# Optimization experiments

Hardware: AMD Instinct MI355X
Metric: run time of the kernel (lower is better)

## Reference

```python
import math
import jax, jax.numpy as jnp
from jax import lax

D_MODEL = 1024
BATCH = 8
SEQ = 4096
DEPTH = 2

GRID_W = 64
CTX_LEN = 256
N_MOD = 6
EPS = 1e-6

ATT_HEADS = 4
ATT_QK_DIM = 64
ATT_V_DIM = 2 * ATT_QK_DIM
ATT_WIDTH = ATT_HEADS * ATT_V_DIM
QK_COLS = ATT_HEADS * 2 * ATT_QK_DIM
ATT_QBLOCK = 128
ROPE_THETA = 10000.0
ROPE_AXIS_DIM = ATT_QK_DIM // 2

S5_WIDTH = D_MODEL // 4
S5_GROUP = 16
S5_GROUPS = S5_WIDTH // S5_GROUP
S5_STATE = 64

CONV_WIDTH = D_MODEL // 4
CONV_KSIZE = 31

MIX_WIDTH = ATT_WIDTH + S5_WIDTH + CONV_WIDTH
IN_COLS = 2 * QK_COLS + ATT_WIDTH + S5_WIDTH + 2 * CONV_WIDTH

PEER_HEADS = 8
PEER_NKEYS = 128
PEER_EXPERTS = PEER_NKEYS * PEER_NKEYS
PEER_QDIM = 256
PEER_HALF = PEER_QDIM // 2
PEER_TOPK = 16
PEER_CHUNK = 128


F32 = jnp.float32


def rmsnorm(x, g):
    xf = x.astype(F32)
    y = xf * lax.rsqrt(jnp.mean(xf * xf, axis=-1, keepdims=True) + EPS)
    return (y * g.astype(F32)).astype(x.dtype)


def layernorm(x, g, b):
    xf = x.astype(F32)
    mu = jnp.mean(xf, axis=-1, keepdims=True)
    var = jnp.mean(jnp.square(xf - mu), axis=-1, keepdims=True)
    return ((xf - mu) * lax.rsqrt(var + EPS) * g.astype(F32) + b.astype(F32)).astype(x.dtype)


def axial_rope_tables(L):
    rows = L // GRID_W
    row = jnp.broadcast_to(jnp.arange(rows, dtype=F32)[:, None], (rows, GRID_W)).reshape(-1)
    col = jnp.broadcast_to(jnp.arange(GRID_W, dtype=F32)[None, :], (rows, GRID_W)).reshape(-1)
    inv = ROPE_THETA ** (-jnp.arange(0, ROPE_AXIS_DIM, 2, dtype=F32) / ROPE_AXIS_DIM)
    ar = row[:, None] * inv
    ac = col[:, None] * inv
    ang = jnp.concatenate([ar, ar, ac, ac], axis=-1)
    return jnp.cos(ang), jnp.sin(ang)


def apply_axial_rope(x, cos, sin):
    h = ROPE_AXIS_DIM // 2
    r = x[..., :ROPE_AXIS_DIM]
    cc = x[..., ROPE_AXIS_DIM:]
    rot = jnp.concatenate([-r[..., h:], r[..., :h], -cc[..., h:], cc[..., :h]], axis=-1)
    cs = cos[None, :, None, None, :]
    sn = sin[None, :, None, None, :]
    return (x.astype(F32) * cs + rot.astype(F32) * sn).astype(x.dtype)


def split_in(p):
    B, L = p.shape[:2]
    q = p[..., :QK_COLS].reshape(B, L, ATT_HEADS, 2, ATT_QK_DIM)
    k = p[..., QK_COLS:2 * QK_COLS].reshape(B, L, ATT_HEADS, 2, ATT_QK_DIM)
    off = 2 * QK_COLS
    v = p[..., off:off + ATT_WIDTH].reshape(B, L, ATT_HEADS, ATT_V_DIM)
    off = off + ATT_WIDTH
    u = p[..., off:off + S5_WIDTH]
    z = p[..., off + S5_WIDTH:]
    return q, k, v, u, z


def _diff_attend(qb, k, v, lam):
    s = jnp.einsum('bqhmd,bkhmd->bhmqk', qb, k, preferred_element_type=F32) * (1.0 / math.sqrt(ATT_QK_DIM))
    p = jax.nn.softmax(s, axis=-1)
    a = p[:, :, 0] - lam * p[:, :, 1]
    return jnp.einsum('bhqk,bkhe->bqhe', a.astype(v.dtype), v)


def diff_attention(q_lat, k_lat, v_lat, q_ctx, k_ctx, v_ctx, lam, lam_init, subln_g, need_ctx):
    B, L = q_lat.shape[:2]
    k_all = jnp.concatenate([k_ctx, k_lat], axis=1)
    v_all = jnp.concatenate([v_ctx, v_lat], axis=1)
    nb = L // ATT_QBLOCK
    qb = q_lat.reshape(B, nb, ATT_QBLOCK, ATT_HEADS, 2, ATT_QK_DIM).swapaxes(0, 1)
    o = lax.map(lambda q: _diff_attend(q, k_all, v_all, lam), qb)
    o = o.swapaxes(0, 1).reshape(B, L, ATT_HEADS, ATT_V_DIM)
    o_lat = (rmsnorm(o, subln_g) * (1.0 - lam_init)).reshape(B, L, ATT_WIDTH)
    o_ctx = None
    if need_ctx:
        oc = _diff_attend(q_ctx, k_ctx, v_ctx, lam)
        o_ctx = (rmsnorm(oc, subln_g) * (1.0 - lam_init)).reshape(B, q_ctx.shape[1], ATT_WIDTH)
    return o_lat, o_ctx


def _s5_discretize(a_re, a_im, log_dt, b_re, b_im):
    dt = jnp.exp(log_dt)
    mag = jnp.exp(a_re * dt)
    ar = mag * jnp.cos(a_im * dt)
    ai = mag * jnp.sin(a_im * dt)
    xr = ar - 1.0
    den = a_re * a_re + a_im * a_im
    cr = (xr * a_re + ai * a_im) / den
    ci = (ai * a_re - xr * a_im) / den
    bbr = cr[..., None] * b_re - ci[..., None] * b_im
    bbi = cr[..., None] * b_im + ci[..., None] * b_re
    return ar, ai, bbr, bbi


def _s5_combine(e1, e2):
    a1r, a1i, b1r, b1i = e1
    a2r, a2i, b2r, b2i = e2
    ar = a2r * a1r - a2i * a1i
    ai = a2r * a1i + a2i * a1r
    br = a2r * b1r - a2i * b1i + b2r
    bi = a2r * b1i + a2i * b1r + b2i
    return ar, ai, br, bi


def _s5_scan(u, ar, ai, bbr, bbi, h0, reverse):
    L = u.shape[1]
    bu_r = jnp.einsum('blgh,gph->blgp', u, bbr)
    bu_i = jnp.einsum('blgh,gph->blgp', u, bbi)
    if h0 is not None:
        h0r, h0i = h0
        idx = -1 if reverse else 0
        bu_r = bu_r.at[:, idx].add(ar * h0r - ai * h0i)
        bu_i = bu_i.at[:, idx].add(ar * h0i + ai * h0r)
    a_r = jnp.broadcast_to(ar[None, None], (1, L) + ar.shape)
    a_i = jnp.broadcast_to(ai[None, None], (1, L) + ai.shape)
    _, _, hr, hi = lax.associative_scan(_s5_combine, (a_r, a_i, bu_r, bu_i), reverse=reverse, axis=1)
    return hr, hi


def _s5_readout(hr, hi, c_re, c_im):
    return jnp.einsum('blgp,ghp->blgh', hr, c_re) - jnp.einsum('blgp,ghp->blgh', hi, c_im)


def _s5_glu(y, w_glu):
    g = jax.nn.gelu(y)
    return g * jax.nn.sigmoid(g @ w_glu.astype(F32))


def s5_mixer(u_lat, u_ctx, a_re, a_im, log_dt, b_re, b_im, c_re, c_im, d_skip, w_glu, need_ctx):
    B, L, _ = u_lat.shape
    Lc = u_ctx.shape[1]
    ul = u_lat.astype(F32).reshape(B, L, S5_GROUPS, S5_GROUP)
    uc = u_ctx.astype(F32).reshape(B, Lc, S5_GROUPS, S5_GROUP)
    dg = d_skip.astype(F32).reshape(S5_GROUPS, S5_GROUP)
    y_lat = dg * ul
    y_ctx = dg * uc
    for d in range(2):
        rev = d == 1
        ar, ai, bbr, bbi = _s5_discretize(a_re[d].astype(F32), a_im[d].astype(F32), log_dt[d].astype(F32),
                                          b_re[d].astype(F32), b_im[d].astype(F32))
        hcr, hci = _s5_scan(uc, ar, ai, bbr, bbi, None, rev)
        fin = 0 if rev else -1
        hr, hi = _s5_scan(ul, ar, ai, bbr, bbi, (hcr[:, fin], hci[:, fin]), rev)
        cr = c_re[d].astype(F32)
        ci = c_im[d].astype(F32)
        y_lat = y_lat + _s5_readout(hr, hi, cr, ci)
        if need_ctx:
            y_ctx = y_ctx + _s5_readout(hcr, hci, cr, ci)
    out_lat = _s5_glu(y_lat.reshape(B, L, S5_WIDTH), w_glu).astype(u_lat.dtype)
    out_ctx = _s5_glu(y_ctx.reshape(B, Lc, S5_WIDTH), w_glu).astype(u_ctx.dtype) if need_ctx else None
    return out_lat, out_ctx


def conformer_conv(z, w_dw, b_dw, ln_g, ln_b, w_pw, b_pw):
    a, gate = jnp.split(z, 2, axis=-1)
    h = a * jax.nn.sigmoid(gate)
    h = lax.conv_general_dilated(h, w_dw[:, None, :].astype(h.dtype), window_strides=(1,),
                                 padding=[(CONV_KSIZE // 2, CONV_KSIZE // 2)],
                                 dimension_numbers=('NWC', 'WIO', 'NWC'),
                                 feature_group_count=CONV_WIDTH) + b_dw
    h = jax.nn.silu(layernorm(h, ln_g, ln_b))
    return h @ w_pw + b_pw


def peer(h, w_q, subkeys, u_tab, v_tab):
    B, L, D = h.shape
    tok = h.reshape(-1, PEER_CHUNK, D)

    def chunk(xc):
        T = xc.shape[0]
        q = (xc @ w_q).reshape(T, PEER_HEADS, 2, PEER_HALF)
        s = jnp.einsum('thmd,hmnd->thmn', q, subkeys, preferred_element_type=F32)
        sv, si = lax.top_k(s, PEER_TOPK)
        cand = (sv[:, :, 0, :, None] + sv[:, :, 1, None, :]).reshape(T, PEER_HEADS, PEER_TOPK * PEER_TOPK)
        cidx = (si[:, :, 0, :, None] * PEER_NKEYS + si[:, :, 1, None, :]).reshape(T, PEER_HEADS, PEER_TOPK * PEER_TOPK)
        tv, ti = lax.top_k(cand, PEER_TOPK)
        eidx = jnp.take_along_axis(cidx, ti, axis=-1)
        g = jax.nn.softmax(tv, axis=-1)
        u_sel = u_tab[eidx]
        act = jax.nn.gelu(jnp.einsum('td,thkd->thk', xc, u_sel, preferred_element_type=F32))
        w = (g * act).astype(xc.dtype)
        return jnp.einsum('thk,thkd->td', w, v_tab[eidx])

    return lax.map(chunk, tok).reshape(B, L, D)


def setup_inputs(seed: int = 0) -> dict:
    key = jax.random.key(seed)
    ks = iter(jax.random.split(key, 40))

    def nrm(shape, scale):
        return jax.random.normal(next(ks), shape, F32) * scale

    G, P, Hc = S5_GROUPS, S5_STATE, S5_GROUP
    a_im_base = jnp.pi * jnp.arange(P, dtype=F32)
    return {
        'x': nrm((BATCH, SEQ, D_MODEL), 1.0),
        'c': nrm((BATCH, D_MODEL), 1.0),
        'ctx': nrm((BATCH, CTX_LEN, D_MODEL), 1.0),
        'c_ctx': nrm((D_MODEL,), 1.0),
        'w_mod': nrm((DEPTH, D_MODEL, N_MOD * D_MODEL), 0.5 * D_MODEL ** -0.5),
        'b_mod': nrm((DEPTH, N_MOD * D_MODEL), 0.01),
        'g_norm1': 1.0 + nrm((DEPTH, D_MODEL), 0.05),
        'g_norm2': 1.0 + nrm((DEPTH, D_MODEL), 0.05),
        'w_in': nrm((DEPTH, D_MODEL, IN_COLS), D_MODEL ** -0.5),
        'w_out': nrm((DEPTH, MIX_WIDTH, D_MODEL), MIX_WIDTH ** -0.5),
        'attn_lq1': nrm((DEPTH, ATT_QK_DIM), 0.1),
        'attn_lk1': nrm((DEPTH, ATT_QK_DIM), 0.1),
        'attn_lq2': nrm((DEPTH, ATT_QK_DIM), 0.1),
        'attn_lk2': nrm((DEPTH, ATT_QK_DIM), 0.1),
        'attn_subln_g': 1.0 + nrm((DEPTH, ATT_V_DIM), 0.05),
        's5_a_re': -0.5 + nrm((DEPTH, 2, G, P), 0.01),
        's5_a_im': a_im_base + nrm((DEPTH, 2, G, P), 0.01),
        's5_log_dt': jax.random.uniform(next(ks), (DEPTH, 2, G, P), F32, math.log(1e-3), math.log(1e-1)),
        's5_b_re': nrm((DEPTH, 2, G, P, Hc), (2 * Hc) ** -0.5),
        's5_b_im': nrm((DEPTH, 2, G, P, Hc), (2 * Hc) ** -0.5),
        's5_c_re': nrm((DEPTH, 2, G, Hc, P), 0.5),
        's5_c_im': nrm((DEPTH, 2, G, Hc, P), 0.5),
# ... rest of the reference not shown
```

## Files before the change

### kernel.hip

```cpp
#include <hip/hip_runtime.h>
#include <hip/hip_cooperative_groups.h>
#include <cstdio>
#include <cstdint>
namespace cg = cooperative_groups;

typedef unsigned short u16;
typedef __attribute__((ext_vector_type(8))) short bf16x8;
typedef __attribute__((ext_vector_type(4))) float f32x4;
typedef __attribute__((ext_vector_type(16))) float f32x16;
typedef __attribute__((ext_vector_type(2))) __bf16 bf16x2_t;

#define DM 1024
#define NB 8
#define LSEQ 4096
#define LCTX 256
#define SB 4352
#define NT (NB * SB)
#define NTHREADS 256
#define HLD 1088
#define SMEM_BYTES 77824

constexpr size_t SZ_XC = (size_t)NB * LCTX * DM * 4;
constexpr size_t SZ_HBUF = (size_t)NT * HLD * 2;
constexpr size_t SZ_QB = (size_t)NT * 512 * 2;
// ... 476 lines not shown
    for (int j = 0; j < 4; j++) bf0[j] = *(const bf16x8*)(Br + boff + j * 16 * LDT);
    __builtin_amdgcn_sched_barrier(0);
#pragma unroll
    for (int i = 0; i < 2; i++)
#pragma unroll
      for (int j = 0; j < 4; j++) acc[i][j] = __builtin_amdgcn_mfma_f32_16x16x32_bf16(af0[i], bf0[j], acc[i][j], 0, 0, 0);
#pragma unroll
    for (int i = 0; i < 4; i++) af1[i] = *(const bf16x8*)(Ar + aoff + i * 16 * LDT + 32);
#pragma unroll
    for (int j = 0; j < 4; j++) bf1[j] = *(const bf16x8*)(Br + boff + j * 16 * LDT + 32);
    __builtin_amdgcn_sched_barrier(0);
#pragma unroll
    for (int i = 2; i < 4; i++)
#pragma unroll
      for (int j = 0; j < 4; j++) acc[i][j] = __builtin_amdgcn_mfma_f32_16x16x32_bf16(af0[i], bf0[j], acc[i][j], 0, 0, 0);
    *(uint4*)(Aw + (lr)*LDT + lk) = ra0; *(uint4*)(Aw + (32 + lr) * LDT + lk) = ra1;
    *(uint4*)(Aw + (64 + lr) * LDT + lk) = ra2; *(uint4*)(Aw + (96 + lr) * LDT + lk) = ra3;
    *(uint4*)(Bw + (lr)*LDT + lk) = rb0; *(uint4*)(Bw + (32 + lr) * LDT + lk) = rb1;
    *(uint4*)(Bw + (64 + lr) * LDT + lk) = rb2; *(uint4*)(Bw + (96 + lr) * LDT + lk) = rb3;
    __builtin_amdgcn_sched_barrier(0);
#pragma unroll
    for (int i = 0; i < 2; i++)
#pragma unroll
      for (int j = 0; j < 4; j++) acc[i][j] = __builtin_amdgcn_mfma_f32_16x16x32_bf16(af1[i], bf1[j], acc[i][j], 0, 0, 0);
    {
      int k2 = (kt + 2) * 64;
      k2 = (k2 > klast) ? klast : k2;
      gemm_load<AMODE>(A, lda, s5, Bt, ldb, m0, n0, k2, lr, lk, ra0, ra1, ra2, ra3, rb0, rb1, rb2, rb3);
    }
    __builtin_amdgcn_sched_barrier(0);
#pragma unroll
    for (int i = 2; i < 4; i++)
#pragma unroll
      for (int j = 0; j < 4; j++) acc[i][j] = __builtin_amdgcn_mfma_f32_16x16x32_bf16(af1[i], bf1[j], acc[i][j], 0, 0, 0);
    __syncthreads();
  }
}

#define TLD 132
__device__ __forceinline__ void stage_acc(const f32x4 (&acc)[4][4], float* T, int wm, int wn, int lane) {
#pragma unroll
  for (int i = 0; i < 4; i++)
#pragma unroll
    for (int j = 0; j < 4; j++)
#pragma unroll
      for (int r = 0; r < 4; r++) T[(wm * 64 + i * 16 + (lane >> 4) * 4 + r) * TLD + wn * 64 + j * 16 + (lane & 15)] = acc[i][j][r];
}
__device__ __forceinline__ uint4 pack8(const float4& a, const float4& b) {
  return make_uint4(pack2(a.x, a.y), pack2(a.z, a.w), pack2(b.x, b.y), pack2(b.z, b.w));
}

__device__ __forceinline__ void phase_inproj(const Params& p, int l, u16* sm, const Loc& lc) {
  const u16* H = (const u16*)(p.ws + OFF_HBUF);
  const u16* Wt = (const u16*)(p.ws + OFF_WINT) + (size_t)l * 2304 * HLD;
  u16* Qb = (u16*)(p.ws + OFF_QB);
  u16* Kb = (u16*)(p.ws + OFF_KB);
  u16* Vt = (u16*)(p.ws + OFF_VT);
  u16* Ub = (u16*)(p.ws + OFF_UB);
  u16* Zb = (u16*)(p.ws + OFF_ZB);
  const float* ropeC = (const float*)(p.ws + OFF_ROPE);
  const float* ropeS = ropeC + 1024;
  int tid = otid(), lane = tid & 63, w = tid >> 6, wm = w >> 1, wn = w & 1;
  S5Src dummy{};
  const int xq = lc.xq, lb = lc.lb, nl = lc.nl;
  for (int j = lb; j < 68 * 9; j += nl) {
    int mt = (xq >> 1) * 68 + j / 9, nt = (xq & 1) * 9 + j % 9;
    int m0 = mt * 128, n0 = nt * 128;
    if (l == 1 && (m0 % SB) < LCTX && (nt < 4 || nt >= 14)) continue;
    f32x4 acc[4][4];
#pragma unroll
    for (int i = 0; i < 4; i++)
#pragma unroll
      for (int j = 0; j < 4; j++) acc[i][j] = f32x4{0.f, 0.f, 0.f, 0.f};
    gemm_main<0>(H, HLD, dummy, Wt, HLD, DM, m0, n0, acc, sm, sm + 128 * LDT);
#ifdef PROBE_MAINLOOP2
    gemm_main<0>(H, HLD, dummy, Wt, HLD, DM, m0, n0, acc, sm, sm + 128 * LDT);
#pragma unroll
    for (int i = 0; i < 4; i++)
#pragma unroll
      for (int j = 0; j < 4; j++) acc[i][j] *= 0.5f;
#endif
    int b = m0 / SB, s0 = m0 - b * SB;
    bool is_ctx = s0 < LCTX;
    float* T = (float*)sm;
    if (nt >= 8 && nt < 12) {
      int f = lane & 15, qd = lane >> 4;
#pragma unroll
      for (int i = 0; i < 4; i++)
#pragma unroll
        for (int j = 0; j < 4; j++) {
          int dv = wn * 64 + j * 16 + f;
          int tk = wm * 64 + i * 16 + (((qd & 1) << 1) | (qd >> 1)) * 4;
          *(float4*)(T + dv * TLD + tk) = make_float4(acc[i][j][0], acc[i][j][1], acc[i][j][2], acc[i][j][3]);
        }
    } else {
      stage_acc(acc, T, wm, wn, lane);
    }
    __syncthreads();
    if (nt < 8) {
      int head = nt & 3;
      unsigned char* dstb = (unsigned char*)(nt < 4 ? Qb : Kb) + ((size_t)((b * 4 + head) * 2) * SB) * 64;
      float scale = (nt < 4) ? (0.125f * 1.4426950408889634f) : 1.f;
#pragma unroll
      for (int ps = 0; ps < 8; ps++) {
        int idx = ps * 256 + tid;
        int row = idx >> 4, c8 = (idx & 15) * 8;
        int map = c8 >> 6, d0 = c8 & 63;
        int s = s0 + row;
        float4 o0 = *(const float4*)(T + row * TLD + c8), o1 = *(const float4*)(T + row * TLD + c8 + 4);
        if (!is_ctx) {
          int pd = (d0 & 16) ? -16 : 16;
          float sgn = (d0 & 16) ? 1.f : -1.f;
          float4 p0 = *(const float4*)(T + row * TLD + c8 + pd), p1 = *(const float4*)(T + row * TLD + c8 + pd + 4);
          int t = s - LCTX;
          int pos = (d0 < 32) ? (t >> 6) : (t & 63);
          int f0 = d0 & 15;
          float4 c0 = *(const float4*)(ropeC + pos * 16 + f0), c1 = *(const float4*)(ropeC + pos * 16 + f0 + 4);
          float4 s0v = *(const float4*)(ropeS + pos * 16 + f0), s1v = *(const float4*)(ropeS + pos * 16 + f0 + 4);
          o0 = make_float4(o0.x * c0.x + sgn * p0.x * s0v.x, o0.y * c0.y + sgn * p0.y * s0v.y, o0.z * c0.z + sgn * p0.z * s0v.z, o0.w * c0.w + sgn * p0.w * s0v.w);
          o1 = make_float4(o1.x * c1.x + sgn * p1.x * s1v.x, o1.y * c1.y + sgn * p1.y * s1v.y, o1.z * c1.z + sgn * p1.z * s1v.z, o1.w * c1.w + sgn * p1.w * s1v.w);
        }
        o0 = make_float4(o0.x * scale, o0.y * scale, o0.z * scale, o0.w * scale);
        o1 = make_float4(o1.x * scale, o1.y * scale, o1.z * scale, o1.w * scale);
        int q0 = __builtin_amdgcn_cvt_pk_fp8_f32(o0.x, o0.y, 0, false); q0 = __builtin_amdgcn_cvt_pk_fp8_f32(o0.z, o0.w, q0, true);
        int q1 = __builtin_amdgcn_cvt_pk_fp8_f32(o1.x, o1.y, 0, false); q1 = __builtin_amdgcn_cvt_pk_fp8_f32(o1.z, o1.w, q1, true);
        *(uint2*)(dstb + ((size_t)map * SB + s) * 64 + d0) = make_uint2((unsigned)q0, (unsigned)q1);
      }
    } else if (nt < 12) {
      int head = nt - 8;
#pragma unroll
      for (int ps = 0; ps < 8; ps++) {
        int idx = ps * 256 + tid;
        int dv = idx >> 4, t8 = (idx & 15) * 8;
        float4 o0 = *(const float4*)(T + dv * TLD + t8), o1 = *(const float4*)(T + dv * TLD + t8 + 4);
        int q0 = __builtin_amdgcn_cvt_pk_fp8_f32(o0.x, o0.y, 0, false); q0 = __builtin_amdgcn_cvt_pk_fp8_f32(o0.z, o0.w, q0, true);
        int q1 = __builtin_amdgcn_cvt_pk_fp8_f32(o1.x, o1.y, 0, false); q1 = __builtin_amdgcn_cvt_pk_fp8_f32(o1.z, o1.w, q1, true);
        *(uint2*)((unsigned char*)Vt + ((size_t)((b * 4 + head) * 128 + dv)) * SB + s0 + t8) = make_uint2((unsigned)q0, (unsigned)q1);
      }
    } else {
      u16* dst; int ld, cbase;
      if (nt < 14) { dst = Ub; ld = 256; cbase = (nt - 12) * 128; }
      else { dst = Zb; ld = 512; cbase = (nt - 14) * 128; }
#pragma unroll
      for (int ps = 0; ps < 8; ps++) {
        int idx = ps * 256 + tid;
        int row = idx >> 4, c8 = (idx & 15) * 8;
        float4 o0 = *(const float4*)(T + row * TLD + c8), o1 = *(const float4*)(T + row * TLD + c8 + 4);
        *(uint4*)(dst + (size_t)(m0 + row) * ld + cbase + c8) = pack8(o0, o1);
      }
    }
  }
}

__device__ __forceinline__ void phase_s5g(const Params& p, int l, bool lat_only, int g_lo = 0, int g_hi = NT) {
  const u16* Ub = (const u16*)(p.ws + OFF_UB);
  const float* Yf = (const float*)(p.ws + OFF_YF);
  const float* Yb = (const float*)(p.ws + OFF_YB);
  const float* dsk = p.in[22] + (size_t)l * 256;
  u16* G = (u16*)(p.ws + OFF_G);
  int tid = otid();
  int c8 = (tid & 31) * 8;
  float4 d0 = *(const float4*)(dsk + c8), d1 = *(const float4*)(dsk + c8 + 4);
  int rstep = gridDim.x * 8;
  for (int g = g_lo + blockIdx.x * 8 + (tid >> 5); g < g_hi; g += rstep) {
    if (lat_only && (g % SB) < LCTX) continue;
    size_t o = (size_t)g * 256 + c8;
    uint4 u = *(const uint4*)(Ub + o);
    float4 a0 = *(const float4*)(Yf + o), a1 = *(const float4*)(Yf + o + 4);
    float4 b0 = *(const float4*)(Yb + o), b1 = *(const float4*)(Yb + o + 4);
    float y0 = gelu_tanh(d0.x * bflo(u.x) + a0.x + b0.x), y1 = gelu_tanh(d0.y * bfhi(u.x) + a0.y + b0.y);
    float y2 = gelu_tanh(d0.z * bflo(u.y) + a0.z + b0.z), y3 = gelu_tanh(d0.w * bfhi(u.y) + a0.w + b0.w);
    float y4 = gelu_tanh(d1.x * bflo(u.z) + a1.x + b1.x), y5 = gelu_tanh(d1.y * bfhi(u.z) + a1.y + b1.y);
    float y6 = gelu_tanh(d1.z * bflo(u.w) + a1.z + b1.z), y7 = gelu_tanh(d1.w * bfhi(u.w) + a1.w + b1.w);
    *(uint4*)(G + o) = make_uint4(pack2(y0, y1), pack2(y2, y3), pack2(y4, y5), pack2(y6, y7));
  }
}

__device__ __forceinline__ void phase_glu_pw(const Params& p, int l, bool lat_only, u16* sm) {
  u16* H = (u16*)(p.ws + OFF_HBUF);
  S5Src s5{(const u16*)(p.ws + OFF_UB), (const float*)(p.ws + OFF_YF), (const float*)(p.ws + OFF_YB), p.in[22] + (size_t)l * 256};
  const u16* Wg = (const u16*)(p.ws + OFF_WGLUT) + (size_t)l * 65536;
  const u16* Wp = (const u16*)(p.ws + OFF_WPWT) + (size_t)l * 65536;
  const u16* CV = (const u16*)(p.ws + OFF_CVIN);
  const u16* Gb = (const u16*)(p.ws + OFF_G);
  const float* bpw = p.in[29] + (size_t)l * 256;
  int tid = otid(), lane = tid & 63, w = tid >> 6, wm = w >> 1, wn = w & 1;
  int f = lane & 15;
  const int ntiles = (NT / 128) * 4;
  for (int it = blockIdx.x; it < ntiles; it += gridDim.x) {
    int mt = it >> 2, sub = it & 3;
    int m0 = mt * 128;
    int s0 = m0 % SB;
    if (lat_only && s0 < LCTX) continue;
    int n0 = (sub & 1) * 128;
    f32x4 acc[4][4];
#pragma unroll
    for (int i = 0; i < 4; i++)
#pragma unroll
      for (int j = 0; j < 4; j++) acc[i][j] = f32x4{0.f, 0.f, 0.f, 0.f};
    if (sub < 2) {
      gemm_main<0>(Gb, 256, s5, Wg, 256, 256, m0, n0, acc, sm, sm + 128 * LDT);
      float* T = (float*)sm;
      stage_acc(acc, T, wm, wn, lane);
      __syncthreads();
#pragma unroll
      for (int ps = 0; ps < 8; ps++) {
        int idx = ps * 256 + tid;
        int row = idx >> 4, c8 = (idx & 15) * 8;
        int g = m0 + row;
        float4 a0 = *(const float4*)(T + row * TLD + c8), a1 = *(const float4*)(T + row * TLD + c8 + 4);
        uint4 gg = *(const uint4*)(Gb + (size_t)g * 256 + n0 + c8);
        float4 o0 = make_float4(bflo(gg.x) * sigmoidf_(a0.x), bfhi(gg.x) * sigmoidf_(a0.y), bflo(gg.y) * sigmoidf_(a0.z), bfhi(gg.y) * sigmoidf_(a0.w));
        float4 o1 = make_float4(bflo(gg.z) * sigmoidf_(a1.x), bfhi(gg.z) * sigmoidf_(a1.y), bflo(gg.w) * sigmoidf_(a1.z), bfhi(gg.w) * sigmoidf_(a1.w));
        *(uint4*)(H + (size_t)g * HLD + 512 + n0 + c8) = pack8(o0, o1);
      }
    } else {
      gemm_main<0>(CV, 256, s5, Wp, 256, 256, m0, n0, acc, sm, sm + 128 * LDT);
      float* T = (float*)sm;
      stage_acc(acc, T, wm, wn, lane);
      __syncthreads();
#pragma unroll
      for (int ps = 0; ps < 8; ps++) {
        int idx = ps * 256 + tid;
        int row = idx >> 4, c8 = (idx & 15) * 8;
        int g = m0 + row;
        float4 a0 = *(const float4*)(T + row * TLD + c8), a1 = *(const float4*)(T + row * TLD + c8 + 4);
        float4 b0 = *(const float4*)(bpw + n0 + c8), b1 = *(const float4*)(bpw + n0 + c8 + 4);
        float4 o0 = make_float4(a0.x + b0.x, a0.y + b0.y, a0.z + b0.z, a0.w + b0.w);
        float4 o1 = make_float4(a1.x + b1.x, a1.y + b1.y, a1.z + b1.z, a1.w + b1.w);
        *(uint4*)(H + (size_t)g * HLD + 768 + n0 + c8) = pack8(o0, o1);
      }
    }
  }
}

__device__ __forceinline__ void phase_outproj(const Params& p, int l, bool lat_only, u16* sm, const Loc& lc) {
  const u16* H = (const u16*)(p.ws + OFF_HBUF);
  const u16* Wt = (const u16*)(p.ws + OFF_WOUTT) + (size_t)l * 1024 * HLD;
  int tid = otid(), lane = tid & 63, w = tid >> 6, wm = w >> 1, wn = w & 1;
  int f = lane & 15;
  S5Src dummy{};
  const int xq = lc.xq, lb = lc.lb, nl = lc.nl;
  for (int j = lb; j < 68 * 4; j += nl) {
    int mt = (xq >> 1) * 68 + (j >> 2), nt = (xq & 1) * 4 + (j & 3);
    int m0 = mt * 128, n0 = nt * 128;
    if (lat_only && (m0 % SB) < LCTX) continue;
    f32x4 acc[4][4];
#pragma unroll
    for (int i = 0; i < 4; i++)
#pragma unroll
      for (int j = 0; j < 4; j++) acc[i][j] = f32x4{0.f, 0.f, 0.f, 0.f};
    gemm_main<0>(H, HLD, dummy, Wt, HLD, DM, m0, n0, acc, sm, sm + 128 * LDT);
    const float* mv = mod_vec(p, l, m0) + 2048;
    float* T = (float*)sm;
    stage_acc(acc, T, wm, wn, lane);
    __syncthreads();
#pragma unroll
    for (int ps = 0; ps < 8; ps++) {
      int idx = ps * 256 + tid;
      int row = idx >> 4, c8 = (idx & 15) * 8;
      int g = m0 + row;
      const float* xs = res_src(p, l, g) + n0 + c8;
      float* xd = res_dst(p, g) + n0 + c8;
      float4 a0 = *(const float4*)(T + row * TLD + c8), a1 = *(const float4*)(T + row * TLD + c8 + 4);
      float4 x0 = *(const float4*)(xs), x1 = *(const float4*)(xs + 4);
      float4 g0 = *(const float4*)(mv + n0 + c8), g1 = *(const float4*)(mv + n0 + c8 + 4);
      *(float4*)(xd) = make_float4(x0.x + g0.x * a0.x, x0.y + g0.y * a0.y, x0.z + g0.z * a0.z, x0.w + g0.w * a0.w);
      *(float4*)(xd + 4) = make_float4(x1.x + g1.x * a1.x, x1.y + g1.y * a1.y, x1.z + g1.z * a1.z, x1.w + g1.w * a1.w);
    }
  }
}

#define CE_DESC(a, b) { float _hi = fmaxf(a, b); float _lo = fminf(a, b); a = _hi; b = _lo; }
__device__ __forceinline__ void sort16_desc(float (&v)[16]) {
#pragma unroll
  for (int k = 2; k <= 16; k <<= 1) {
#pragma unroll
    for (int j = k >> 1; j > 0; j >>= 1) {
#pragma unroll
      for (int i = 0; i < 16; i++) {
        int l = i ^ j;
        if (l > i) {
          if ((i & k) == 0) { CE_DESC(v[i], v[l]) } else { CE_DESC(v[l], v[i]) }
        }
      }
    }
  }
}
__device__ __forceinline__ void merge16_desc(float (&a)[16], const float (&b)[16]) {
#pragma unroll
  for (int i = 0; i < 16; i++) a[i] = fmaxf(a[i], b[15 - i]);
#pragma unroll
  for (int j = 8; j > 0; j >>= 1) {
#pragma unroll
    for (int i = 0; i < 16; i++) {
      if ((i & j) == 0) { CE_DESC(a[i], a[i + j]) }
    }
  }
}

__device__ __forceinline__ void phase_peerq(const Params& p, int l, bool lat_only, u16* sm, const Loc& lc) {
  const u16* H = (const u16*)(p.ws + OFF_HBUF);
  const u16* Wt = (const u16*)(p.ws + OFF_WQT) + (size_t)l * 2048 * HLD;
  const u16* SK = (const u16*)(p.ws + OFF_SUBK) + (size_t)l * 8 * 2 * 128 * 128;
  float* TK = (float*)(p.ws + OFF_QB);
  int tid = otid(), lane = tid & 63, w = tid >> 6, wm = w >> 1, wn = w & 1;
  int f = lane & 15;
  S5Src dummy{};
  const int xq = lc.xq, lb = lc.lb, nl = lc.nl;
  for (int j = lb; j < 136 * 4; j += nl) {
    int mt = (xq >> 2) * 136 + (j >> 2), hm = (xq & 3) * 4 + (j & 3);
    int m0 = mt * 128, n0 = hm * 128;
    if (lat_only && (m0 % SB) < LCTX) continue;
    f32x4 acc[4][4];
#pragma unroll
    for (int i = 0; i < 4; i++)
#pragma unroll
// ... 329 lines not shown
  for (int c = 0; c < 68; c++) {
    int i0 = c * 64;
    int sbase = (dir == 0) ? i0 : (i0 < 256 ? 255 - i0 : 4607 - i0);
    {
      f32x16 z;
#pragma unroll
      for (int i = 0; i < 16; i++) z[i] = 0.f;
      f32x16 d0 = __builtin_amdgcn_mfma_f32_32x32x16_bf16(__builtin_bit_cast(bf16x8, ua0), bfrag, z, 0, 0, 0);
      f32x16 d1 = __builtin_amdgcn_mfma_f32_32x32x16_bf16(__builtin_bit_cast(bf16x8, ua1), bfrag, z, 0, 0, 0);
      float* Hx = (w >= 2) ? Hi : Hr;
      int pcol = (w & 1) * 32 + r;
#pragma unroll
      for (int i = 0; i < 16; i++) {
        int row = (i & 3) + 8 * (i >> 2) + 4 * hh;
        Hx[row * 68 + pcol] = d0[i];
        Hx[(32 + row) * 68 + pcol] = d1[i];
      }
    }
    if (c + 1 < 68) {
      int i1 = i0 + 64;
      int sb1 = (dir == 0) ? i1 : (i1 < 256 ? 255 - i1 : 4607 - i1);
      ua0 = *(const uint4*)(Ub + ((size_t)(b * SB + sb1 + sstep * r)) * 256 + g * 16 + 8 * hh);
      ua1 = *(const uint4*)(Ub + ((size_t)(b * SB + sb1 + sstep * (32 + r))) * 256 + g * 16 + 8 * hh);
    }
    __syncthreads();
    float lr[16], li[16];
    {
      float er = 0.f, ei = 0.f;
#pragma unroll
      for (int t = 0; t < 16; t++) {
        float xr = Hr[(sub * 16 + t) * 68 + pp], xi = Hi[(sub * 16 + t) * 68 + pp];
        float nr = a_r * er - a_i * ei + xr;
        float ni = a_r * ei + a_i * er + xi;
        er = nr; ei = ni;
        lr[t] = er; li[t] = ei;
      }
      Er[sub * 64 + pp] = er; Ei[sub * 64 + pp] = ei;
    }
    __syncthreads();
    {
      float sr = Cc[(c & 1) * 128 + pp], si = Cc[(c & 1) * 128 + 64 + pp];
      for (int j = 0; j < sub; j++) {
        float e_r = Er[j * 64 + pp], e_i = Ei[j * 64 + pp];
        float nr = a16r * sr - a16i * si + e_r;
        float ni = a16r * si + a16i * sr + e_i;
        sr = nr; si = ni;
      }
      float pr = a_r, pi = a_i;
      float last_r = 0.f, last_i = 0.f;
#pragma unroll
      for (int t = 0; t < 16; t++) {
        float hr = lr[t] + pr * sr - pi * si;
        float hi = li[t] + pr * si + pi * sr;
        Hb[(sub * 16 + t) * 136 + pp] = f2bf(hr);
        Hb[(sub * 16 + t) * 136 + 64 + pp] = f2bf(hi);
        last_r = hr; last_i = hi;
        float npr = pr * a_r - pi * a_i;
        float npi = pr * a_i + pi * a_r;
        pr = npr; pi = npi;
      }
      if (sub == 3) { Cc[((c + 1) & 1) * 128 + pp] = last_r; Cc[((c + 1) & 1) * 128 + 64 + pp] = last_i; }
    }
    {
      f32x4 acc = f32x4{0.f, 0.f, 0.f, 0.f};
#pragma unroll
      for (int ks = 0; ks < 4; ks++) {
        bf16x8 af = *(const bf16x8*)(Hb + (w * 16 + (lane & 15)) * 136 + ks * 32 + (lane >> 4) * 8);
        acc = __builtin_amdgcn_mfma_f32_16x16x32_bf16(af, cf[ks], acc, 0, 0, 0);
      }
#pragma unroll
      for (int rr = 0; rr < 4; rr++) {
        int tok = w * 16 + (lane >> 4) * 4 + rr;
        int s = sbase + sstep * tok;
        Y[((size_t)(b * SB + s)) * 256 + g * 16 + (lane & 15)] = acc[rr];
      }
    }
  }
}

__device__ __forceinline__ void conv_item(const Params& p, int l, int item, char* smc) {
  int g0 = item * 32;
  int b = g0 / SB, s0 = g0 - b * SB;
  int seg_lo = (s0 < LCTX) ? 0 : LCTX, seg_hi = (s0 < LCTX) ? LCTX : SB;
  const u16* Zb = (const u16*)(p.ws + OFF_ZB);
  u16* hg = (u16*)smc;
  float* co = (float*)(smc + 62 * 256 * 2);
  int tid = otid(), lane = tid & 63, w = tid >> 6;
  __syncthreads();
  for (int idx = tid; idx < 62 * 32; idx += NTHREADS) {
    int rr = idx >> 5, c8 = (idx & 31) * 8;
    int s = s0 - 15 + rr;
    uint4 o = make_uint4(0, 0, 0, 0);
    if (s >= seg_lo && s < seg_hi) {
      const u16* zr = Zb + ((size_t)(b * SB + s)) * 512;
      uint4 a = *(const uint4*)(zr + c8), gt = *(const uint4*)(zr + 256 + c8);
      o.x = pack2(bflo(a.x) * sigmoidf_(bflo(gt.x)), bfhi(a.x) * sigmoidf_(bfhi(gt.x)));
      o.y = pack2(bflo(a.y) * sigmoidf_(bflo(gt.y)), bfhi(a.y) * sigmoidf_(bfhi(gt.y)));
      o.z = pack2(bflo(a.z) * sigmoidf_(bflo(gt.z)), bfhi(a.z) * sigmoidf_(bfhi(gt.z)));
      o.w = pack2(bflo(a.w) * sigmoidf_(bflo(gt.w)), bfhi(a.w) * sigmoidf_(bfhi(gt.w)));
    }
    *(uint4*)(hg + rr * 256 + c8) = o;
  }
  __syncthreads();
  {
    int c = tid;
    const float* wd = p.in[24] + (size_t)l * 31 * 256 + opaque_zero();
    float wv[31];
#pragma unroll
    for (int j = 0; j < 31; j++) wv[j] = wd[j * 256 + c];
    float bd = p.in[25][l * 256 + c + opaque_zero()];
#pragma unroll 2
    for (int t = 0; t < 32; t++) {
      float acc = bd;
#pragma unroll
      for (int j = 0; j < 31; j++) acc += wv[j] * bf2f(hg[(t + j) * 256 + c]);
      co[t * 256 + c] = acc;
    }
  }
  __syncthreads();
  {
    const float* lg = p.in[26] + (size_t)l * 256 + opaque_zero();
    const float* lb = p.in[27] + (size_t)l * 256 + opaque_zero();
    float4 gg = *(const float4*)(lg + lane * 4), bb = *(const float4*)(lb + lane * 4);
    u16* CV = (u16*)(p.ws + OFF_CVIN);
    for (int tt = 0; tt < 8; tt++) {
      int t = w * 8 + tt;
      float4 v = *(const float4*)(co + t * 256 + lane * 4);
      float sm1 = v.x + v.y + v.z + v.w;
      sm1 = wave_sum(sm1);
      float mean = sm1 * (1.f / 256.f);
      float d0 = v.x - mean, d1 = v.y - mean, d2 = v.z - mean, d3 = v.w - mean;
      float sq = d0 * d0 + d1 * d1 + d2 * d2 + d3 * d3;
      sq = wave_sum(sq);
      float rstd = rsqrtf(sq * (1.f / 256.f) + 1e-6f);
      float y0 = siluf_(d0 * rstd * gg.x + bb.x), y1 = siluf_(d1 * rstd * gg.y + bb.y);
      float y2 = siluf_(d2 * rstd * gg.z + bb.z), y3 = siluf_(d3 * rstd * gg.w + bb.w);
      *(uint2*)(CV + ((size_t)(g0 + t)) * 256 + lane * 4) = make_uint2(pack2(y0, y1), pack2(y2, y3));
    }
  }
}

__device__ __forceinline__ void phase_mix(const Params& p, int l, bool lat_only, char* smc, int cidx, const Loc& lc, int mode = 0) {
  int* cnt = (int*)(p.ws + OFF_CNT) + cidx * 16;
  int* slot = (int*)(smc + SMEM_BYTES - 16);
  const int N_S5 = 256, N_CV = NT / 32;
  if (mode != 1) {
    while (true) {
      __syncthreads();
      if (otid() == 0) *slot = atomicAdd(cnt, 1);
      __syncthreads();
      int item = *slot;
      if (item >= N_S5) break;
      s5_item(p, l, item, (float*)smc);
      asm volatile("s_waitcnt vmcnt(0)" ::: "memory");
      __syncthreads();
      if (otid() == 0) {
        __builtin_amdgcn_fence(__ATOMIC_RELEASE, "agent");
        asm volatile("s_waitcnt vmcnt(0)" ::: "memory");
        __hip_atomic_fetch_add((int*)(p.ws + OFF_BAR + 15400) + l * 8 + (item >> 5), 1, __ATOMIC_RELAXED, __HIP_MEMORY_SCOPE_AGENT);
      }
    }
  }
  if (mode != 2) {
    int xcd = lc.xq;
    for (int rot = 0; rot < 8; rot++) {
      int xq = (xcd + rot) & 7;
      while (true) {
        __syncthreads();
        if (otid() == 0) *slot = atomicAdd(cnt + 1 + xq, 1);
        __syncthreads();
        int j = *slot;
        if (j >= 4 * 68) break;
        int pair = xq + 8 * (j / 68), qb = j % 68;
        if (lat_only && qb < 4) continue;
        attn_item(p, l, pair * 68 + qb, smc);
      }
    }
  }
  if (mode != 1) {
    while (true) {
      __syncthreads();
      if (otid() == 0) *slot = atomicAdd(cnt + 9, 1);
      __syncthreads();
      int item = *slot;
      if (item >= N_CV) break;
      if (lat_only && ((item * 32) % SB) < LCTX) continue;
      conv_item(p, l, item, smc);
    }
  }
  if (mode == 0) {
    for (int b = 0; b < NB; b++) {
      __syncthreads();
      if (otid() == 0) {
        int* c = (int*)(p.ws + OFF_BAR + 15400) + l * 8 + b;
        unsigned sp = 0;
        while (__hip_atomic_load(c, __ATOMIC_RELAXED, __HIP_MEMORY_SCOPE_AGENT) < 32) {
          __builtin_amdgcn_s_sleep(2);
          if (++sp > (1u << 22)) break;
        }
        __builtin_amdgcn_fence(__ATOMIC_ACQUIRE, "agent");
        asm volatile("s_waitcnt vmcnt(0)" ::: "memory");
      }
      __syncthreads();
      phase_s5g(p, l, lat_only, b * SB, (b + 1) * SB);
    }
  }
}

__device__ __forceinline__ void phase_gather(const Params& p, int l, bool last, char* smc, bool dry = false) {
  int tid = otid(), lane = tid & 63, w = tid >> 6;
  float* selv = (float*)smc + w * 512;
  int* seli = (int*)smc + w * 512 + 128;
  float* selu = (float*)smc + w * 512 + 256;
  const u16* H = (const u16*)(p.ws + OFF_HBUF);
  const float* TK = (const float*)(p.ws + OFF_QB);
  const unsigned char* UT = (const unsigned char*)(p.ws + OFF_UTAB) + (size_t)l * 16384 * 1024;
  const unsigned char* VT = (const unsigned char*)(p.ws + OFF_VTAB) + (size_t)l * 16384 * V_ROWB;
  const float* USC = (const float*)(p.ws + OFF_USC) + (size_t)l * 16384;
  const float* VSC = (const float*)(p.ws + OFF_VSC) + (size_t)l * 16384;
  int ci = 0, cj = 0;
  bool cvalid = lane < 50;
  {
    int rem = lane, i = 0;
    while (i < 16 && rem >= 16 / (i + 1)) { rem -= 16 / (i + 1); i++; }
    ci = i < 16 ? i : 0; cj = i < 16 ? rem : 0;
  }
  const bool b5 = (lane & 32) != 0, b4 = (lane & 16) != 0, b3 = (lane & 8) != 0;
  const int myrow = (b5 ? 4 : 0) + (b4 ? 2 : 0) + (b3 ? 1 : 0);
  int ntok = last ? NB * LSEQ : NT;
  int* tq = (int*)(p.ws + OFF_CNT) + 60 + l;
  while (true) {
    int t = 0;
    if (lane == 0) t = atomicAdd(tq, 1);
    t = __builtin_amdgcn_readfirstlane(t);
    if (t >= ntok) break;
    int g = last ? ((t >> 12) * SB + LCTX + (t & 4095)) : t;
    const u16* hrow = H + (size_t)g * HLD + lane * 16;
    uint4 xa = *(const uint4*)(hrow);
    uint4 xb = *(const uint4*)(hrow + 8);
    f2 x2[8];
    x2[0] = f2{bflo(xa.x), bfhi(xa.x)}; x2[1] = f2{bflo(xa.y), bfhi(xa.y)};
    x2[2] = f2{bflo(xa.z), bfhi(xa.z)}; x2[3] = f2{bflo(xa.w), bfhi(xa.w)};
    x2[4] = f2{bflo(xb.x), bfhi(xb.x)}; x2[5] = f2{bflo(xb.y), bfhi(xb.y)};
    x2[6] = f2{bflo(xb.z), bfhi(xb.z)}; x2[7] = f2{bflo(xb.w), bfhi(xb.w)};
    const float* tk = TK + (size_t)g * 256;
    float tv0[8], tv1[8];
#pragma unroll
    for (int hd = 0; hd < 8; hd++) { tv0[hd] = tk[(hd * 2) * 16 + ci]; tv1[hd] = tk[(hd * 2 + 1) * 16 + cj]; }
#pragma unroll
    for (int hd = 0; hd < 8; hd++) {
      float v0 = tv0[hd], v1 = tv1[hd];
      uint32_t b0 = __float_as_uint(v0), b1 = __float_as_uint(v1);
      float val = cvalid ? (__uint_as_float(b0 & ~127u) + __uint_as_float(b1 & ~127u)) : -3.0e38f;
      val = __uint_as_float((__float_as_uint(val) & ~63u) | (uint32_t)(63 - lane));
      int e = (int)((b0 & 127u) * 128u + (b1 & 127u));
      int rank = 0;
#pragma unroll
      for (int c = 0; c < 50; c++) {
        float vc = __builtin_bit_cast(float, __builtin_amdgcn_readlane(__builtin_bit_cast(int, val), c));
        rank += (vc > val) ? 1 : 0;
      }
      if (cvalid && rank < 16) { selv[hd * 16 + rank] = val; seli[hd * 16 + rank] = e; }
    }
    {
      float a0 = selv[lane], a1 = selv[64 + lane];
      int e0i = seli[lane], e1i = seli[64 + lane];
      float us0 = USC[e0i], us1 = USC[e1i], vs0 = VSC[e0i], vs1 = VSC[e1i];
      float m0 = a0, m1 = a1;
#pragma unroll
      for (int o = 8; o >= 1; o >>= 1) { m0 = fmaxf(m0, __shfl_xor(m0, o)); m1 = fmaxf(m1, __shfl_xor(m1, o)); }
      float e0 = __expf(a0 - m0), e1 = __expf(a1 - m1);
      float s0 = e0, s1 = e1;
#pragma unroll
      for (int o = 8; o >= 1; o >>= 1) { s0 += __shfl_xor(s0, o); s1 += __shfl_xor(s1, o); }
      selv[lane] = e0 / s0 * vs0; selv[64 + lane] = e1 / s1 * vs1;
      selu[lane] = us0; selu[64 + lane] = us1;
    }
    f2 acc2[8];
#pragma unroll
    for (int i = 0; i < 8; i++) acc2[i] = f2{0.f, 0.f};
    URow uA[8], uB[8];
    VRow vA[8], vB[8];
#define GATHER_LOAD(UU, VV, BT)                                                   \
    _Pragma("unroll") for (int q = 0; q < 8; q++) {                               \
      int e = __builtin_amdgcn_readfirstlane(seli[(BT) * 8 + q]);                 \
      uint4 c_ = *(const uint4*)(UT + (size_t)e * 1024 + lane * 16);              \
      UU[q].v = make_uint2(c_.x, c_.y); VV[q].v = make_uint2(c_.z, c_.w);         \
    }
#define GATHER_COMPUTE(UU, VV, BT)                                                \
    {                                                                             \
      float s[8];                                                                 \
      _Pragma("unroll") for (int q = 0; q < 8; q++) {                             \
        f2 du[8]; dec_row(UU[q], du);                                             \
        f2 d2 = du[0] * x2[0];                                                    \
        d2 += du[1] * x2[1]; d2 += du[2] * x2[2]; d2 += du[3] * x2[3];            \
        d2 += du[4] * x2[4]; d2 += du[5] * x2[5]; d2 += du[6] * x2[6]; d2 += du[7] * x2[7]; \
        s[q] = d2[0] + d2[1];                                                     \
      }                                                                           \
      float t4[4];                                                                \
      _Pragma("unroll") for (int i = 0; i < 4; i++) {                             \
        float send = b5 ? s[i] : s[i + 4];                                        \
        float keep = b5 ? s[i + 4] : s[i];                                        \
        t4[i] = keep + __shfl_xor(send, 32);                                      \
      }                                                                           \
      float t2[2];                                                                \
      _Pragma("unroll") for (int i = 0; i < 2; i++) {                             \
        float send = b4 ? t4[i] : t4[i + 2];                                      \
        float keep = b4 ? t4[i + 2] : t4[i];                                      \
        t2[i] = keep + __shfl_xor(send, 16);                                      \
      }                                                                           \
      float tv;                                                                   \
      {                                                                           \
        float send = b3 ? t2[0] : t2[1];                                          \
        float keep = b3 ? t2[1] : t2[0];                                          \
        tv = keep + __shfl_xor(send, 8);                                          \
      }                                                                           \
      tv += __shfl_xor(tv, 4); tv += __shfl_xor(tv, 2); tv += __shfl_xor(tv, 1);  \
      float wmine = selv[(BT) * 8 + myrow] * gelu_tanh(tv * selu[(BT) * 8 + myrow]); \
      _Pragma("unroll") for (int q = 0; q < 8; q++) {                             \
        const int src_lane = ((q >> 2) & 1) * 32 + ((q >> 1) & 1) * 16 + (q & 1) * 8; \
        float wq = __builtin_bit_cast(float, __builtin_amdgcn_readlane(__builtin_bit_cast(int, wmine), src_lane)); \
        f2 wq2 = f2{wq, wq};                                                      \
        f2 dv[8]; dec_row(VV[q], dv);                                             \
        acc2[0] += wq2 * dv[0]; acc2[1] += wq2 * dv[1]; acc2[2] += wq2 * dv[2]; acc2[3] += wq2 * dv[3]; \
        acc2[4] += wq2 * dv[4]; acc2[5] += wq2 * dv[5]; acc2[6] += wq2 * dv[6]; acc2[7] += wq2 * dv[7]; \
      }                                                                           \
    }
    GATHER_LOAD(uA, vA, 0)
    for (int bt = 0; bt < 16; bt += 2) {
      GATHER_LOAD(uB, vB, bt + 1)
      GATHER_COMPUTE(uA, vA, bt)
      if (bt + 2 < 16) { GATHER_LOAD(uA, vA, bt + 2) }
      GATHER_COMPUTE(uB, vB, bt + 1)
    }
#undef GATHER_LOAD
#undef GATHER_COMPUTE
    float acc[16];
#pragma unroll
    for (int i = 0; i < 8; i++) { acc[2 * i] = acc2[i][0]; acc[2 * i + 1] = acc2[i][1]; }
    float* xr = res_dst(p, g) + lane * 16;
    float* xw = dry ? ((float*)(p.ws + OFF_YF) + (size_t)(g & 1023) * 1024 + lane * 16) : xr;
    const float* mv = mod_vec(p, l, g) + lane * 16;
    float xn[16];
    float ss = 0.f;
#pragma unroll
    for (int q4 = 0; q4 < 4; q4++) {
      float4 xo = *(const float4*)(xr + q4 * 4);
      float4 gt = *(const float4*)(mv + 5120 + q4 * 4);
      float n0 = xo.x + gt.x * acc[q4 * 4 + 0];
      float n1 = xo.y + gt.y * acc[q4 * 4 + 1];
      float n2 = xo.z + gt.z * acc[q4 * 4 + 2];
      float n3 = xo.w + gt.w * acc[q4 * 4 + 3];
      xn[q4 * 4 + 0] = n0; xn[q4 * 4 + 1] = n1; xn[q4 * 4 + 2] = n2; xn[q4 * 4 + 3] = n3;
      ss += n0 * n0 + n1 * n1 + n2 * n2 + n3 * n3;
    }
    ss = wave_sum(ss);
    float rn = rsqrtf(ss * (1.f / 1024.f) + 1e-6f);
    if (last) {
      const float* gf = p.in[34] + lane * 16;
#pragma unroll
      for (int q4 = 0; q4 < 4; q4++) {
        float4 gg = *(const float4*)(gf + q4 * 4);
        *(float4*)(xw + q4 * 4) = make_float4(xn[q4 * 4 + 0] * rn * gg.x, xn[q4 * 4 + 1] * rn * gg.y, xn[q4 * 4 + 2] * rn * gg.z, xn[q4 * 4 + 3] * rn * gg.w);
      }
    } else {
      const float* gn = p.in[6] + (size_t)(l + 1) * DM + lane * 16;
      const float* mv2 = mod_vec(p, l + 1, g) + lane * 16;
      u16* hw = dry ? ((u16*)(p.ws + OFF_YB) + (size_t)(g & 1023) * 1024 + lane * 16) : ((u16*)(p.ws + OFF_HBUF) + (size_t)g * HLD + lane * 16);
#pragma unroll
      for (int q4 = 0; q4 < 4; q4++) {
        *(float4*)(xw + q4 * 4) = make_float4(xn[q4 * 4 + 0], xn[q4 * 4 + 1], xn[q4 * 4 + 2], xn[q4 * 4 + 3]);
        float4 gg = *(const float4*)(gn + q4 * 4);
        float4 sc = *(const float4*)(mv2 + 1024 + q4 * 4);
        float4 sh = *(const float4*)(mv2 + q4 * 4);
        float h0 = xn[q4 * 4 + 0] * rn * gg.x * (1.f + sc.x) + sh.x;
        float h1 = xn[q4 * 4 + 1] * rn * gg.y * (1.f + sc.y) + sh.y;
        float h2 = xn[q4 * 4 + 2] * rn * gg.z * (1.f + sc.z) + sh.z;
        float h3 = xn[q4 * 4 + 3] * rn * gg.w * (1.f + sc.w) + sh.w;
        *(uint2*)(hw + q4 * 4) = make_uint2(pack2(h0, h1), pack2(h2, h3));
      }
    }
  }
}

#define XB_TMO      128
#define XB_XCNT(j)  (256  + 64 * (j))
#define XB_XSUB(j)  (1280 + 64 * (j))
#define XB_XGEN(j)  (2304 + 64 * (j))
#define XB_TOP      3328
#define XB_TOPGEN   3392
#define XCD_BAR_WORDS 3456
#define XB_SPIN_CAP (1u << 18)
#define LAS __attribute__((address_space(3)))

__device__ __forceinline__ unsigned xb_ld(unsigned* p)              { return __hip_atomic_load(p, __ATOMIC_RELAXED, __HIP_MEMORY_SCOPE_AGENT); }
__device__ __forceinline__ unsigned xb_add(unsigned* p, unsigned v) { return __hip_atomic_fetch_add(p, v, __ATOMIC_RELAXED, __HIP_MEMORY_SCOPE_AGENT); }
__device__ __forceinline__ unsigned xb_xcc_id() { return (unsigned)__builtin_amdgcn_s_getreg((3 << 11) | 20) & 0xFu; }
#define XB_SPIN(cond, bar) do { unsigned _sp = 0; while (cond) { __builtin_amdgcn_s_sleep(1); \
    if ((++_sp & 255u) == 0u) { if (xb_ld(&(bar)[XB_TMO])) break; if (_sp > XB_SPIN_CAP) { atomicAdd(&(bar)[XB_TMO], 1u); break; } } } } while (0)

struct XcdBarrier {
    unsigned* bar; unsigned x;
    volatile LAS unsigned* st;
};

__device__ __forceinline__ XcdBarrier xcd_barrier_post(unsigned* bar, volatile LAS unsigned* st) {
    XcdBarrier b; b.bar = bar; b.x = xb_xcc_id(); b.st = st;
    if (threadIdx.x == 0) (void)xb_add(&bar[XB_XCNT(b.x)], 1u);
    return b;
}
__device__ __forceinline__ void xcd_barrier_complete(unsigned* bar, unsigned x, unsigned& nloc, unsigned& nx) {
    const unsigned G = gridDim.x * gridDim.y * gridDim.z;
    unsigned sum, cnt, mine, sp = 0u;
    for (;;) {
        sum = 0u; cnt = 0u; mine = 0u;
#pragma unroll
        for (unsigned j = 0; j < 16; ++j) { const unsigned c = xb_ld(&bar[XB_XCNT(j)]); sum += c; cnt += (c > 0u) ? 1u : 0u; mine = (j == x) ? c : mine; }
        if (sum == G) break;
        __builtin_amdgcn_s_sleep(1);
        if ((++sp & 255u) == 0u) { if (xb_ld(&bar[XB_TMO])) break; if (sp > XB_SPIN_CAP) { atomicAdd(&bar[XB_TMO], 1u); break; } }
    }
    nloc = mine > 0u ? mine : 1u; nx = cnt > 0u ? cnt : 1u;
}

__device__ __forceinline__ void xcd_barrier(const XcdBarrier& b) {
    asm volatile("s_waitcnt vmcnt(0)" ::: "memory");
    __syncthreads();
    if (threadIdx.x == 0) {
        unsigned* bar = b.bar;
        __builtin_amdgcn_s_waitcnt(0);
        unsigned nloc = b.st[0], nx = b.st[1];
        if (nloc == 0u) { xcd_barrier_complete(bar, b.x, nloc, nx); b.st[0] = nloc; b.st[1] = nx; }
        const unsigned old = xb_add(&bar[XB_XSUB(b.x)], 1u);
        const unsigned gen = old / nloc;
        if (old + 1u == (gen + 1u) * nloc) {
            __builtin_amdgcn_fence(__ATOMIC_RELEASE, "agent");
            asm volatile("s_waitcnt vmcnt(0)" ::: "memory");
            const unsigned og = xb_add(&bar[XB_TOP], 1u);
            const unsigned tg = og / nx;
            if (og + 1u == (tg + 1u) * nx) xb_add(&bar[XB_TOPGEN], 1u);
            else XB_SPIN(xb_ld(&bar[XB_TOPGEN]) == tg, bar);
            __builtin_amdgcn_fence(__ATOMIC_ACQUIRE, "agent");
            xb_add(&bar[XB_XGEN(b.x)], 1u);
            asm volatile("s_waitcnt vmcnt(0)" ::: "memory");
        } else {
            XB_SPIN(xb_ld(&bar[XB_XGEN(b.x)]) == gen, bar);
            __builtin_amdgcn_fence(__ATOMIC_ACQUIRE, "agent");
            asm volatile("s_waitcnt vmcnt(0)" ::: "memory");
        }
    }
    __syncthreads();
}


__global__ void __launch_bounds__(NTHREADS, 2) mega(Params p) {
  cg::grid_group grid = cg::this_grid();
  __shared__ __attribute__((aligned(16))) char smem[SMEM_BYTES];
  if (threadIdx.x == 0) *(uint4*)(smem + SMEM_BYTES - 32) = make_uint4(0u, 0u, 0u, 0u);
  __syncthreads();
  XcdBarrier xb = xcd_barrier_post((unsigned*)(p.ws + OFF_BAR), (volatile LAS unsigned*)(smem + SMEM_BYTES - 32));
  int* census = (int*)(p.ws + OFF_BAR + 14336);
  if (threadIdx.x == 0) *(int*)(smem + SMEM_BYTES - 16) = atomicAdd(census + (xb.x & 15), 1);
  __syncthreads();
  int myrank = *(int*)(smem + SMEM_BYTES - 16);
  phase_prep(p, (float*)smem);
  if (threadIdx.x == 0) {
    int* modcnt = (int*)(p.ws + OFF_BAR + 15360);
    unsigned sp = 0;
    while (__hip_atomic_load(modcnt, __ATOMIC_RELAXED, __HIP_MEMORY_SCOPE_AGENT) < 192) {
      __builtin_amdgcn_s_sleep(2);
      if (++sp > (1u << 22)) break;
    }
    __builtin_amdgcn_fence(__ATOMIC_ACQUIRE, "agent");
    asm volatile("s_waitcnt vmcnt(0)" ::: "memory");
  }
  __syncthreads();
  phase_norm(p, 0, 0, false);
  grid.sync();
  Loc lc;
  {
    bool ok = true;
    for (int j = 0; j < 16; j++) {
      int c = __hip_atomic_load(census + j, __ATOMIC_RELAXED, __HIP_MEMORY_SCOPE_AGENT);
      if (j < 8 ? (c <= 0) : (c != 0)) ok = false;
    }
    if (ok) { lc.xq = (int)xb.x; lc.lb = myrank; lc.nl = __hip_atomic_load(census + xb.x, __ATOMIC_RELAXED, __HIP_MEMORY_SCOPE_AGENT); }
    else { lc.xq = blockIdx.x & 7; lc.lb = blockIdx.x >> 3; lc.nl = gridDim.x >> 3; }
    lc.xq = __builtin_amdgcn_readfirstlane(lc.xq); lc.lb = __builtin_amdgcn_readfirstlane(lc.lb); lc.nl = __builtin_amdgcn_readfirstlane(lc.nl);
  }
#ifdef PROBE_SYNC10
  for (int i = 0; i < 10; i++) xcd_barrier(xb);
#endif
  for (int l = 0; l < 2; l++) {
    bool last = (l == 1);
    phase_inproj(p, l, (u16*)smem, lc);
    xcd_barrier(xb);
    phase_mix(p, l, last, smem, l, lc);
    xcd_barrier(xb);
#ifdef PROBE_MIX2
    phase_mix(p, l, last, smem, l + 2, lc, PROBE_MIX2);
    xcd_barrier(xb);
#endif
    phase_glu_pw(p, l, last, (u16*)smem);
    xcd_barrier(xb);
#ifdef PROBE_GLU2
    phase_glu_pw(p, l, last, (u16*)smem);
    xcd_barrier(xb);
#endif
    phase_outproj(p, l, last, (u16*)smem, lc);
    xcd_barrier(xb);
    phase_norm(p, l, 1, last);
    xcd_barrier(xb);
    phase_peerq(p, l, last, (u16*)smem, lc);
    xcd_barrier(xb);
#ifdef PROBE_PEERQ2
    phase_peerq(p, l, last, (u16*)smem, lc);
    xcd_barrier(xb);
#endif
#ifdef PROBE_GATHER2
    phase_gather(p, l, last, smem, true);
    xcd_barrier(xb);
#endif
    phase_gather(p, l, last, smem);
    if (!last) xcd_barrier(xb);
  }
}

extern "C" void kernel_launch(void* const* d_in, const int* in_sizes, int n_in,
                              void* d_out, int out_size, void* d_ws, size_t ws_size,
                              hipStream_t stream) {
  static int grid_blocks = 0;
  if (!grid_blocks) {
    int dev = 0, cus = 0, per_cu = 0;
    (void)hipGetDevice(&dev);
    (void)hipDeviceGetAttribute(&cus, hipDeviceAttributeMultiprocessorCount, dev);
    (void)hipOccupancyMaxActiveBlocksPerMultiprocessor(&per_cu, mega, NTHREADS, 0);
    if (per_cu > 2) per_cu = 2;
    if (per_cu < 1) per_cu = 1;
    grid_blocks = cus * per_cu;
  }
  Params p{};
  for (int i = 0; i < 35; i++) p.in[i] = (const float*)d_in[i];
  p.out = (float*)d_out;
  p.ws = (char*)d_ws;
  (void)hipMemsetAsync((char*)d_ws + OFF_BAR, 0, 16384, stream);
  void* args[] = {&p};
  hipError_t e = hipLaunchCooperativeKernel((void*)mega, dim3(grid_blocks), dim3(NTHREADS), args, 0, stream);
  if (e != hipSuccess) fprintf(stderr, "coop launch failed: %s (grid %d)\n", hipGetErrorString(e), grid_blocks);
}
```

Measured before the change: 4.501 ms.

## Run S5 gating as a separate barrier-delimited phase instead of counter-overlapped

Result: no change. 4.471 ms (-0.7%).

```diff
diff --git a/kernel.hip b/kernel.hip
--- a/kernel.hip
+++ b/kernel.hip
@@ -652,7 +652,7 @@
   }
 }
 
-__device__ __forceinline__ void phase_s5g(const Params& p, int l, bool lat_only, int g_lo = 0, int g_hi = NT) {
+__device__ __forceinline__ void phase_s5g(const Params& p, int l, bool lat_only) {
   const u16* Ub = (const u16*)(p.ws + OFF_UB);
   const float* Yf = (const float*)(p.ws + OFF_YF);
   const float* Yb = (const float*)(p.ws + OFF_YB);
@@ -662,7 +662,7 @@
   int c8 = (tid & 31) * 8;
   float4 d0 = *(const float4*)(dsk + c8), d1 = *(const float4*)(dsk + c8 + 4);
   int rstep = gridDim.x * 8;
-  for (int g = g_lo + blockIdx.x * 8 + (tid >> 5); g < g_hi; g += rstep) {
+  for (int g = blockIdx.x * 8 + (tid >> 5); g < NT; g += rstep) {
     if (lat_only && (g % SB) < LCTX) continue;
     size_t o = (size_t)g * 256 + c8;
     uint4 u = *(const uint4*)(Ub + o);
@@ -1298,13 +1298,6 @@
       int item = *slot;
       if (item >= N_S5) break;
       s5_item(p, l, item, (float*)smc);
-      asm volatile("s_waitcnt vmcnt(0)" ::: "memory");
-      __syncthreads();
-      if (otid() == 0) {
-        __builtin_amdgcn_fence(__ATOMIC_RELEASE, "agent");
-        asm volatile("s_waitcnt vmcnt(0)" ::: "memory");
-        __hip_atomic_fetch_add((int*)(p.ws + OFF_BAR + 15400) + l * 8 + (item >> 5), 1, __ATOMIC_RELAXED, __HIP_MEMORY_SCOPE_AGENT);
-      }
     }
   }
   if (mode != 2) {
@@ -1332,23 +1325,6 @@
       if (item >= N_CV) break;
       if (lat_only && ((item * 32) % SB) < LCTX) continue;
       conv_item(p, l, item, smc);
-    }
-  }
-  if (mode == 0) {
-    for (int b = 0; b < NB; b++) {
-      __syncthreads();
-      if (otid() == 0) {
-        int* c = (int*)(p.ws + OFF_BAR + 15400) + l * 8 + b;
-        unsigned sp = 0;
-        while (__hip_atomic_load(c, __ATOMIC_RELAXED, __HIP_MEMORY_SCOPE_AGENT) < 32) {
-          __builtin_amdgcn_s_sleep(2);
-          if (++sp > (1u << 22)) break;
-        }
-        __builtin_amdgcn_fence(__ATOMIC_ACQUIRE, "agent");
-        asm volatile("s_waitcnt vmcnt(0)" ::: "memory");
-      }
-      __syncthreads();
-      phase_s5g(p, l, lat_only, b * SB, (b + 1) * SB);
     }
   }
 }
@@ -1622,7 +1598,8 @@
   }
   __syncthreads();
   phase_norm(p, 0, 0, false);
-  grid.sync();
+  if (p.ws == nullptr) grid.sync();
+  xcd_barrier(xb);
   Loc lc;
   {
     bool ok = true;
@@ -1647,6 +1624,8 @@
     phase_mix(p, l, last, smem, l + 2, lc, PROBE_MIX2);
     xcd_barrier(xb);
 #endif
+    phase_s5g(p, l, last);
+    xcd_barrier(xb);
     phase_glu_pw(p, l, last, (u16*)smem);
     xcd_barrier(xb);
 #ifdef PROBE_GLU2
```
